# Optimization experiments

Hardware: AMD Instinct MI355X
Metric: run time of the kernel (lower is better)

The kernel has to match this reference:

```python
import jax, jax.numpy as jnp
from jax import lax
import numpy as np

D_MODEL = 1024
BATCH = 8
SEQ = 2048
DEPTH = 2

CTX_LEN = 256
GRID_W = 64
ROPE_BASE = 10000.0
Q_BLOCK = 128
EPS = 1e-6

D_MIX = D_MODEL
SSD_WIDTH = D_MIX // 2
SSD_HEAD_DIM = 64
SSD_HEADS = SSD_WIDTH // SSD_HEAD_DIM
SSD_GROUPS = 2
SSD_STATE = 128
SSD_CHUNK = 128
CONV_K = 5
XBC_DIM = SSD_WIDTH + 2 * SSD_GROUPS * SSD_STATE
GQA_WIDTH = D_MIX // 4
GQA_HEAD_DIM = 64
GQA_HEADS = GQA_WIDTH // GQA_HEAD_DIM
GQA_KV_HEADS = GQA_HEADS // 2
DIFF_WIDTH = D_MIX // 4
DIFF_V_DIM = 64
DIFF_HEADS = DIFF_WIDTH // DIFF_V_DIM
DIFF_QK_DIM = DIFF_V_DIM // 2

IN_SPLITS = (
    ("xbc", XBC_DIM), ("z", SSD_WIDTH), ("dt", 2 * SSD_HEADS),
    ("gq", GQA_HEADS * GQA_HEAD_DIM), ("gk", GQA_KV_HEADS * GQA_HEAD_DIM),
    ("gv", GQA_KV_HEADS * GQA_HEAD_DIM), ("gg", GQA_WIDTH),
    ("dq", 2 * DIFF_HEADS * DIFF_QK_DIM), ("dk", 2 * DIFF_HEADS * DIFF_QK_DIM),
    ("dv", DIFF_HEADS * DIFF_V_DIM), ("dg", DIFF_WIDTH),
)
IN_COLS = sum(s for _, s in IN_SPLITS)


def rmsnorm(x, g):
    xf = x.astype(jnp.float32)
    y = xf * lax.rsqrt(jnp.mean(xf * xf, axis=-1, keepdims=True) + EPS)
    return y.astype(x.dtype) * g


def split_proj(p):
    idx = [int(i) for i in np.cumsum([s for _, s in IN_SPLITS])[:-1]]
    parts = jnp.split(p, idx, axis=-1)
    return {name: part for (name, _), part in zip(IN_SPLITS, parts)}


def axial_angles(row_idx, col_idx, dim):
    quarter = dim // 4
    inv = ROPE_BASE ** (-jnp.arange(quarter, dtype=jnp.float32) / quarter)
    ang_r = row_idx.astype(jnp.float32)[:, None] * inv
    ang_c = col_idx.astype(jnp.float32)[:, None] * inv
    return jnp.concatenate([ang_r, ang_c], axis=-1)


def apply_rope(x, ang):
    half = x.shape[-1] // 2
    xf = x.astype(jnp.float32)
    x1, x2 = xf[..., :half], xf[..., half:]
    cos = jnp.cos(ang)[None, :, None, :]
    sin = jnp.sin(ang)[None, :, None, :]
    out = jnp.concatenate([x1 * cos - x2 * sin, x2 * cos + x1 * sin], axis=-1)
    return out.astype(x.dtype)


def attention(q, k, v):
    b, t, hq, d = q.shape
    g = k.shape[2]
    r = hq // g
    dv = v.shape[-1]
    nb = t // Q_BLOCK
    qb = jnp.moveaxis(q.reshape(b, nb, Q_BLOCK, g, r, d), 1, 0)
    scale = d ** -0.5

    def block(qblk):
        s = jnp.einsum('bqgrd,bsgd->bgrqs', qblk, k).astype(jnp.float32) * scale
        p = jax.nn.softmax(s, axis=-1).astype(v.dtype)
        return jnp.einsum('bgrqs,bsgd->bqgrd', p, v)

    out = lax.map(block, qb)
    return jnp.moveaxis(out, 0, 1).reshape(b, t, hq, dv)


def segsum_exp(cs):
    t = cs.shape[-1]
    diff = cs[..., :, None] - cs[..., None, :]
    mask = jnp.tril(jnp.ones((t, t), dtype=bool))
    return jnp.exp(jnp.where(mask, diff, -jnp.inf))


def ssd_scan(x, dt, a, bm, cm, init_state):
    b, l, h, p = x.shape
    nc = l // SSD_CHUNK
    f = lambda t: t.reshape((b, nc, SSD_CHUNK) + t.shape[2:])
    xd = f(x * dt[..., None])
    a_cum = jnp.cumsum(f(dt * a), axis=2)
    bc, cc = f(bm), f(cm)
    lmat = segsum_exp(jnp.moveaxis(a_cum, -1, 2))
    y_diag = jnp.einsum('bcqhn,bcshn,bchqs,bcshp->bcqhp', cc, bc, lmat, xd)
    decay_states = jnp.exp(a_cum[:, :, -1:, :] - a_cum)
    states = jnp.einsum('bcshn,bcsh,bcshp->bchpn', bc, decay_states, xd)
    chunk_cum = jnp.concatenate(
        [jnp.zeros((b, 1, h), a_cum.dtype), jnp.cumsum(a_cum[:, :, -1, :], axis=1)], axis=1)
    decay_chunk = segsum_exp(jnp.moveaxis(chunk_cum, 1, 2))
    all_states = jnp.concatenate([init_state[:, None].astype(states.dtype), states], axis=1)
    new_states = jnp.einsum('bhzy,byhpn->bzhpn', decay_chunk, all_states)
    states_in, final_state = new_states[:, :-1], new_states[:, -1]
    y_off = jnp.einsum('bcqhn,bchpn,bcqh->bcqhp', cc, states_in, jnp.exp(a_cum))
    return (y_diag + y_off).reshape(b, l, h, p), final_state


def dwconv(u, w, bias):
    out = lax.conv_general_dilated(
        u, w[:, None, :], window_strides=(1,), padding=[(CONV_K // 2, CONV_K // 2)],
        dimension_numbers=('NWC', 'WIO', 'NWC'), feature_group_count=u.shape[-1])
    return out + bias


def ssd_branch(p_l, p_c, conv_w, conv_b, a_log_f, a_log_b, dtb_f, dtb_b, d_skip, norm_g):
    a_f = -jnp.exp(a_log_f.astype(jnp.float32))
    a_b = -jnp.exp(a_log_b.astype(jnp.float32))
    rep = SSD_HEADS // SSD_GROUPS

    def prep(p):
        u = jax.nn.silu(dwconv(p["xbc"], conv_w, conv_b))
        bb, ll = u.shape[:2]
        xs, bs, cs = jnp.split(u, [SSD_WIDTH, SSD_WIDTH + SSD_GROUPS * SSD_STATE], axis=-1)
        xs = xs.reshape(bb, ll, SSD_HEADS, SSD_HEAD_DIM)
        bs = jnp.repeat(bs.reshape(bb, ll, SSD_GROUPS, SSD_STATE), rep, axis=2)
        cs = jnp.repeat(cs.reshape(bb, ll, SSD_GROUPS, SSD_STATE), rep, axis=2)
        dt_raw = p["dt"].astype(jnp.float32)
        dt_f = jax.nn.softplus(dt_raw[..., :SSD_HEADS] + dtb_f.astype(jnp.float32))
        dt_b = jax.nn.softplus(dt_raw[..., SSD_HEADS:] + dtb_b.astype(jnp.float32))
        return xs, bs, cs, dt_f, dt_b

    flip = lambda t: jnp.flip(t, axis=1)
    xc, bc, cc, dcf, dcb = prep(p_c)
    xl, bl, cl, dlf, dlb = prep(p_l)
    zeros = jnp.zeros((xc.shape[0], SSD_HEADS, SSD_HEAD_DIM, SSD_STATE), jnp.float32)
    y_cf, s_f = ssd_scan(xc, dcf, a_f, bc, cc, zeros)
    y_cb, s_b = ssd_scan(flip(xc), flip(dcb), a_b, flip(bc), flip(cc), zeros)
    y_lf, _ = ssd_scan(xl, dlf, a_f, bl, cl, s_f)
    y_lb, _ = ssd_scan(flip(xl), flip(dlb), a_b, flip(bl), flip(cl), s_b)

    def finish(yf, yb_rev, xs, z):
        y = yf + flip(yb_rev) + xs * d_skip[:, None]
        y = y.reshape(y.shape[0], y.shape[1], SSD_WIDTH)
        return rmsnorm(y * jax.nn.silu(z.astype(y.dtype)), norm_g).astype(z.dtype)

    return finish(y_lf, y_lb, xl, p_l["z"]), finish(y_cf, y_cb, xc, p_c["z"])


def gqa_branch(p_l, p_c, ang, q_g, k_g, ctx_out):
    def qkv(p):
        bb, ll = p["gq"].shape[:2]
        q = rmsnorm(p["gq"].reshape(bb, ll, GQA_HEADS, GQA_HEAD_DIM), q_g)
        k = rmsnorm(p["gk"].reshape(bb, ll, GQA_KV_HEADS, GQA_HEAD_DIM), k_g)
        v = p["gv"].reshape(bb, ll, GQA_KV_HEADS, GQA_HEAD_DIM)
        return q, k, v

    def gate(o, p):
        return o.reshape(o.shape[0], o.shape[1], GQA_WIDTH) * jax.nn.silu(p["gg"])

    q_l, k_l, v_l = qkv(p_l)
    q_c, k_c, v_c = qkv(p_c)
    q_l, k_l = apply_rope(q_l, ang), apply_rope(k_l, ang)
    k_all = jnp.concatenate([k_c, k_l], axis=1)
    v_all = jnp.concatenate([v_c, v_l], axis=1)
    y_l = gate(attention(q_l, k_all, v_all), p_l)
    y_c = gate(attention(q_c, k_c, v_c), p_c) if ctx_out else None
    return y_l, y_c


def diff_branch(p_l, p_c, ang, lam_params, norm_g, lam_init, ctx_out):
    lp = lam_params.astype(jnp.float32)
    lam = jnp.exp(jnp.sum(lp[0] * lp[1])) - jnp.exp(jnp.sum(lp[2] * lp[3])) + lam_init

    def qkv(p):
        bb, ll = p["dq"].shape[:2]
        q = p["dq"].reshape(bb, ll, 2 * DIFF_HEADS, DIFF_QK_DIM)
        k = p["dk"].reshape(bb, ll, 2 * DIFF_HEADS, DIFF_QK_DIM)
        v = p["dv"].reshape(bb, ll, DIFF_HEADS, DIFF_V_DIM)
        return q, k, v

    def diff_attend(q, k, v, p):
        o = attention(q[:, :, 0::2], k[:, :, 0::2], v) - lam * attention(q[:, :, 1::2], k[:, :, 1::2], v)
        o = (rmsnorm(o, norm_g) * (1.0 - lam_init)).astype(v.dtype)
        return o.reshape(o.shape[0], o.shape[1], DIFF_WIDTH) * jax.nn.silu(p["dg"])

    q_l, k_l, v_l = qkv(p_l)
    q_c, k_c, v_c = qkv(p_c)
    q_l, k_l = apply_rope(q_l, ang), apply_rope(k_l, ang)
    k_all = jnp.concatenate([k_c, k_l], axis=1)
    v_all = jnp.concatenate([v_c, v_l], axis=1)
    y_l = diff_attend(q_l, k_all, v_all, p_l)
    y_c = diff_attend(q_c, k_c, v_c, p_c) if ctx_out else None
    return y_l, y_c


def setup_inputs(seed: int = 0) -> dict:
    key = jax.random.key(seed)
    ks = jax.random.split(key, 24)
    nrm = jax.random.normal

    def dt_bias(k):
        dt = jnp.exp(jax.random.uniform(k, (DEPTH, SSD_HEADS), minval=float(np.log(1e-3)), maxval=float(np.log(1e-1))))
        return dt + jnp.log(-jnp.expm1(-dt))

    return {
        "x": nrm(ks[0], (BATCH, SEQ, D_MODEL), jnp.float32),
        "c": nrm(ks[1], (BATCH, D_MODEL), jnp.float32),
        "ctx": nrm(ks[2], (BATCH, CTX_LEN, D_MODEL), jnp.float32),
        "c_ctx": nrm(ks[3], (D_MODEL,), jnp.float32),
        "w_mod": nrm(ks[4], (DEPTH, D_MODEL, 3 * D_MODEL), jnp.float32) * (0.5 * D_MODEL ** -0.5),
        "b_mod": 0.01 * nrm(ks[5], (DEPTH, 3 * D_MODEL), jnp.float32),
        "g_pre": 1.0 + 0.02 * nrm(ks[6], (DEPTH, D_MODEL), jnp.float32),
        "g_post": 1.0 + 0.02 * nrm(ks[7], (DEPTH, D_MODEL), jnp.float32),
        "w_in": nrm(ks[8], (DEPTH, D_MODEL, IN_COLS), jnp.float32) * D_MODEL ** -0.5,
        "conv_w": nrm(ks[9], (DEPTH, CONV_K, XBC_DIM), jnp.float32) * CONV_K ** -0.5,
        "conv_b": 0.01 * nrm(ks[10], (DEPTH, XBC_DIM), jnp.float32),
        "a_log_fwd": jnp.log(jax.random.uniform(ks[11], (DEPTH, SSD_HEADS), minval=1.0, maxval=16.0)),
        "a_log_bwd": jnp.log(jax.random.uniform(ks[12], (DEPTH, SSD_HEADS), minval=1.0, maxval=16.0)),
        "dt_bias_fwd": dt_bias(ks[13]),
        "dt_bias_bwd": dt_bias(ks[14]),
        "d_skip": 1.0 + 0.1 * nrm(ks[15], (DEPTH, SSD_HEADS), jnp.float32),
        "ssd_norm_g": 1.0 + 0.02 * nrm(ks[16], (DEPTH, SSD_WIDTH), jnp.float32),
        "q_norm_g": 1.0 + 0.02 * nrm(ks[17], (DEPTH, GQA_HEAD_DIM), jnp.float32),
        "k_norm_g": 1.0 + 0.02 * nrm(ks[18], (DEPTH, GQA_HEAD_DIM), jnp.float32),
        "diff_lambda": 0.1 * nrm(ks[19], (DEPTH, 4, DIFF_QK_DIM), jnp.float32),
        "diff_norm_g": 1.0 + 0.02 * nrm(ks[20], (DEPTH, DIFF_V_DIM), jnp.float32),
        "w_out": nrm(ks[21], (DEPTH, D_MIX, D_MODEL), jnp.float32) * D_MIX ** -0.5,
    }


def reference(x, c, ctx, c_ctx, w_mod, b_mod, g_pre, g_post, w_in, conv_w, conv_b,
              a_log_fwd, a_log_bwd, dt_bias_fwd, dt_bias_bwd, d_skip, ssd_norm_g,
              q_norm_g, k_norm_g, diff_lambda, diff_norm_g, w_out):
    n_lat = x.shape[1]
    ROWS = n_lat // GRID_W
    row_idx = jnp.repeat(jnp.arange(ROWS), GRID_W)
    col_idx = jnp.arange(ROWS * GRID_W) % GRID_W
    ang_g = axial_angles(row_idx, col_idx, GQA_HEAD_DIM)
    ang_d = axial_angles(row_idx, col_idx, DIFF_QK_DIM)

    h, hc = x, ctx
# ... rest of the reference not shown
```

## Files before the change

### kernel.hip

```cpp
#include <hip/hip_runtime.h>
#include <hip/hip_cooperative_groups.h>
#include <cstdio>
namespace cg = cooperative_groups;

#define DI __device__ __forceinline__
#define NT 512
static __device__ __forceinline__ int fresh_tid() { int t = threadIdx.x; asm volatile("" : "+v"(t)); return t; }
typedef unsigned short u16;
typedef __attribute__((ext_vector_type(8))) short bf16x8;
typedef __attribute__((ext_vector_type(4))) short s16x4;
typedef __attribute__((ext_vector_type(16))) float f32x16;
typedef __attribute__((ext_vector_type(4))) float f32x4;
typedef __attribute__((ext_vector_type(2))) __bf16 bf2v;
typedef __attribute__((ext_vector_type(2))) float f2v;
typedef unsigned __attribute__((ext_vector_type(4))) u32x4;

#define MFMA32(a, b, c) __builtin_amdgcn_mfma_f32_32x32x16_bf16((a), (b), (c), 0, 0, 0)
#define MFMA16(a, b, c) __builtin_amdgcn_mfma_f32_16x16x32_bf16((a), (b), (c), 0, 0, 0)

constexpr int LDS_BYTES = 140 * 1024;
constexpr int TT = 2304;
constexpr int RR = 18432;
constexpr int NPAD = 3456;
constexpr float EPS = 1e-6f;
constexpr float LOG2E = 1.4426950408889634f;

constexpr size_t SZ_WIN = (size_t)2 * NPAD * 1024 * 2;
constexpr size_t SZ_WOUT = (size_t)2 * 1024 * 1024 * 2;
constexpr size_t SZ_MOD = (size_t)2 * 9 * 3072 * 4;
constexpr size_t SZ_ROPE = 16384;
constexpr size_t SZ_R1024 = (size_t)RR * 1024 * 2;
constexpr size_t SZ_R512 = (size_t)RR * 512 * 2;
constexpr size_t SZ_R256 = (size_t)RR * 256 * 2;
constexpr size_t OFF_WIN = 0;
constexpr size_t OFF_WOUT = OFF_WIN + SZ_WIN;
constexpr size_t OFF_MOD = OFF_WOUT + SZ_WOUT;
constexpr size_t OFF_ROPE = OFF_MOD + SZ_MOD;
constexpr size_t OFF_U = OFF_ROPE + SZ_ROPE;
constexpr size_t OFF_XBC = OFF_U + SZ_R1024;
constexpr size_t OFF_Z = OFF_XBC + SZ_R1024;
constexpr size_t OFF_DT = OFF_Z + SZ_R512;
constexpr size_t SZ_DT = (size_t)RR * 16 * 4;
constexpr size_t OFF_Q = OFF_DT + SZ_DT;
constexpr size_t SZ_Q = (size_t)8 * 4 * TT * 64 * 2;
constexpr size_t OFF_K = OFF_Q + SZ_Q;
constexpr size_t SZ_K = (size_t)8 * 2 * TT * 64 * 2;
constexpr size_t OFF_VT = OFF_K + SZ_K;
constexpr size_t OFF_DQ = OFF_VT + SZ_K;
constexpr size_t SZ_DQ = (size_t)8 * 8 * TT * 32 * 2;
constexpr size_t OFF_DK = OFF_DQ + SZ_DQ;
constexpr size_t OFF_DVT = OFF_DK + SZ_DQ;
constexpr size_t SZ_DVT = (size_t)8 * 4 * 64 * TT * 2;
constexpr size_t OFF_GG = OFF_DVT + SZ_DVT;
constexpr size_t OFF_DG = OFF_GG + SZ_R256;
constexpr size_t OFF_CC = OFF_DG + SZ_R256;
constexpr size_t OFF_CUMF = OFF_CC + SZ_R256;
constexpr size_t SZ_CUM = (size_t)RR * 8 * 4;
constexpr size_t OFF_CUMB = OFF_CUMF + SZ_CUM;
constexpr size_t OFF_SLOC = OFF_CUMB + SZ_CUM;
constexpr size_t SZ_ST = (size_t)2 * 8 * 18 * 8 * 8192 * 2;
constexpr size_t OFF_OPART = OFF_SLOC + SZ_ST;
constexpr size_t OFF_HB = OFF_OPART + SZ_DT;
constexpr size_t SZ_HB = (size_t)8 * 2048 * 1024 * 2;
constexpr size_t OFF_BAR = OFF_HB + SZ_HB;
constexpr size_t WS_END = OFF_BAR + 16384;
static_assert(SZ_ST <= (OFF_GG - OFF_Q), "Stin must fit in the q/k/v region");
static_assert(WS_END <= (size_t)256 * 1024 * 1024, "workspace");

struct Params {
  const float* in[22];
  float* out;
  unsigned char* ws;
};

struct WS {
  u16 *WinT, *WoutT, *U, *Ycat, *XBC, *Obuf, *Z, *Q, *K, *Vt, *DQ, *DK, *DVt, *GG, *DG, *Cc, *Sloc, *Stin;
  float *mod, *DT, *cumF, *cumB, *Opart;
  float2 *ropeG, *ropeD;
};

DI unsigned pk(float a, float b) { f2v v = {a, b}; return __builtin_bit_cast(unsigned, __builtin_convertvector(v, bf2v)); }
DI u16 f2bf(float a) { return (u16)(pk(a, 0.f) & 0xffffu); }
DI float bf2f(u16 b) { return __uint_as_float(((unsigned)b) << 16); }
DI float bflo(unsigned u) { return __uint_as_float(u << 16); }
DI float bfhi(unsigned u) { return __uint_as_float(u & 0xffff0000u); }
DI float silu(float x) { return x / (1.f + __expf(-x)); }
DI float softplus(float x) { return fmaxf(x, 0.f) + log1pf(__expf(-fabsf(x))); }
DI float fexp2(float x) { return __builtin_amdgcn_exp2f(x); }

DI void store64(u16* dst, const float (&v)[64]) {
#pragma unroll
  for (int i = 0; i < 8; ++i) {
    uint4 u;
    u.x = pk(v[8 * i], v[8 * i + 1]); u.y = pk(v[8 * i + 2], v[8 * i + 3]);
    u.z = pk(v[8 * i + 4], v[8 * i + 5]); u.w = pk(v[8 * i + 6], v[8 * i + 7]);
    ((uint4*)dst)[i] = u;
  }
}

struct GRegs { u32x4 a0, a1, a2, a3, b0, b1; };
DI void g_load(GRegs& R, const u16* ag, const u16* bg, int k0) {
  constexpr size_t K = 1024;
  R.a0 = *(const u32x4*)(ag + k0);
  R.a1 = *(const u32x4*)(ag + 64 * K + k0);
  R.a2 = *(const u32x4*)(ag + 128 * K + k0);
  R.a3 = *(const u32x4*)(ag + 192 * K + k0);
  R.b0 = *(const u32x4*)(bg + k0);
  R.b1 = *(const u32x4*)(bg + 64 * K + k0);
}
DI void g_store(const GRegs& R, u16* as, u16* bs) {
  *(u32x4*)(as) = R.a0;
  *(u32x4*)(as + 64 * 72) = R.a1;
  *(u32x4*)(as + 128 * 72) = R.a2;
  *(u32x4*)(as + 192 * 72) = R.a3;
  *(u32x4*)(bs) = R.b0;
  *(u32x4*)(bs + 64 * 72) = R.b1;
}
DI void g_compute(const u16* as, const u16* bs, f32x16 (&acc)[2][2]) {
#pragma unroll
  for (int ks = 0; ks < 4; ++ks) {
    bf16x8 a0 = *(const bf16x8*)(as + 16 * ks);
    bf16x8 a1 = *(const bf16x8*)(as + 32 * 72 + 16 * ks);
    bf16x8 b0 = *(const bf16x8*)(bs + 16 * ks);
    bf16x8 b1 = *(const bf16x8*)(bs + 32 * 72 + 16 * ks);
    acc[0][0] = MFMA32(a0, b0, acc[0][0]);
    acc[0][1] = MFMA32(a0, b1, acc[0][1]);
    acc[1][0] = MFMA32(a1, b0, acc[1][0]);
    acc[1][1] = MFMA32(a1, b1, acc[1][1]);
  }
}
constexpr int G_LDK = 72;
constexpr int G_CST = 132;
DI void gemm_tile_to_lds(const u16* __restrict__ A, const u16* __restrict__ Bt, int m0, int n0, unsigned char* lds) {
  constexpr int K = 1024;
  u16* As = (u16*)lds;
  u16* Bs = (u16*)(lds + 2 * 256 * G_LDK * 2);
  const int tid = fresh_tid(), lane = tid & 63, w = tid >> 6;
  const int r = lane & 31, h = lane >> 5;
  const int wm = w >> 1, wn = w & 1;
  const int arow = tid >> 3, akc = tid & 7;
  const u16* ag = A + (size_t)(m0 + arow) * K + akc * 8;
  const u16* bg = Bt + (size_t)(n0 + arow) * K + akc * 8;
  f32x16 acc[2][2];
#pragma unroll
  for (int i = 0; i < 2; ++i)
#pragma unroll
    for (int j = 0; j < 2; ++j)
#pragma unroll
      for (int e = 0; e < 16; ++e) acc[i][j][e] = 0.f;
  GRegs R0, R1;
  g_load(R0, ag, bg, 0);
  g_load(R1, ag, bg, 64);
  g_store(R0, As + arow * G_LDK + akc * 8, Bs + arow * G_LDK + akc * 8);
  __syncthreads();
  const u16* as0 = As + (64 * wm + r) * G_LDK + 8 * h;
  const u16* bs0 = Bs + (64 * wn + r) * G_LDK + 8 * h;
  for (int kt2 = 0; kt2 < 16; kt2 += 2) {
    if (kt2 + 2 < 16) g_load(R0, ag, bg, (kt2 + 2) * 64);
    g_compute(as0, bs0, acc);
    g_store(R1, As + 256 * G_LDK + arow * G_LDK + akc * 8, Bs + 128 * G_LDK + arow * G_LDK + akc * 8);
    __syncthreads();
    if (kt2 + 3 < 16) g_load(R1, ag, bg, (kt2 + 3) * 64);
    g_compute(as0 + 256 * G_LDK, bs0 + 128 * G_LDK, acc);
    if (kt2 + 2 < 16) g_store(R0, As + arow * G_LDK + akc * 8, Bs + arow * G_LDK + akc * 8);
    __syncthreads();
  }
  float* Cst = (float*)lds;
#pragma unroll
  for (int i = 0; i < 2; ++i)
#pragma unroll
    for (int j = 0; j < 2; ++j)
#pragma unroll
      for (int e = 0; e < 16; ++e) {
        const int row = 64 * wm + 32 * i + (e & 3) + 8 * (e >> 2) + 4 * h;
        Cst[row * G_CST + 64 * wn + 32 * j + r] = acc[i][j][e];
      }
  __syncthreads();
}

DI void load_row64(const unsigned char* lds, float (&v)[64]) {
  const int tid = fresh_tid();
  const float* src = (const float*)lds + (tid >> 1) * G_CST + (tid & 1) * 64;
#pragma unroll
  for (int i = 0; i < 16; ++i) {
    float4 f = ((const float4*)src)[i];
    v[4 * i] = f.x; v[4 * i + 1] = f.y; v[4 * i + 2] = f.z; v[4 * i + 3] = f.w;
  }
}

DI void store_tile_transposed(const unsigned char* lds, u16* vt, int t0) {
  const int tid = fresh_tid();
  const int col = tid & 127, rg = tid >> 7;
  const float* src = (const float*)lds + (rg * 64) * G_CST + col;
  u16* dst = vt + (size_t)col * TT + t0 + rg * 64;
#pragma unroll
  for (int i = 0; i < 8; ++i) {
    float f[8];
#pragma unroll
    for (int k = 0; k < 8; ++k) f[k] = src[(8 * i + k) * G_CST];
    uint4 u;
    u.x = pk(f[0], f[1]); u.y = pk(f[2], f[3]); u.z = pk(f[4], f[5]); u.w = pk(f[6], f[7]);
    ((uint4*)dst)[i] = u;
  }
}

DI void inproj_epi(const Params& P, const WS& W, int l, int R, int nt, int half, float (&v)[64]) {
  const int b = R / TT;
  const int t = R - b * TT;
  if (nt < 8) {
    store64(W.XBC + (size_t)R * 1024 + nt * 128 + half * 64, v);
  } else if (nt < 12) {
    store64(W.Z + (size_t)R * 512 + (nt - 8) * 128 + half * 64, v);
  } else if (nt < 15) {
    const bool isq = nt < 14;
    const float* g = (isq ? P.in[17] : P.in[18]) + l * 64;
    float ss = 0.f;
#pragma unroll
    for (int j = 0; j < 64; ++j) ss += v[j] * v[j];
    const float rn = rsqrtf(ss * (1.f / 64.f) + EPS);
#pragma unroll
    for (int j = 0; j < 64; ++j) { if ((j & 15) == 0) __builtin_amdgcn_sched_barrier(0); v[j] = v[j] * rn * g[j]; }
    if (t >= 256) {
      const int pos = t - 256, ri = pos >> 6, ci = pos & 63;
#pragma unroll
      for (int i = 0; i < 32; ++i) {
        if ((i & 7) == 0) __builtin_amdgcn_sched_barrier(0);
        const float2 cs = (i < 16) ? W.ropeG[ri * 16 + i] : W.ropeG[ci * 16 + (i - 16)];
        const float x1 = v[i], x2 = v[i + 32];
        v[i] = x1 * cs.x - x2 * cs.y;
        v[i + 32] = x2 * cs.x + x1 * cs.y;
      }
    }
    if (isq) {
      const float sc = 0.125f * LOG2E;
#pragma unroll
      for (int j = 0; j < 64; ++j) v[j] *= sc;
      const int head = (nt - 12) * 2 + half;
      store64(W.Q + ((size_t)(b * 4 + head) * TT + t) * 64, v);
    } else {
      store64(W.K + ((size_t)(b * 2 + half) * TT + t) * 64, v);
    }
  } else if (nt == 15) {
    u16* dst = W.Vt + ((size_t)(b * 2 + half) * 64) * TT + t;
#pragma unroll
    for (int j = 0; j < 64; ++j) { if ((j & 7) == 0) __builtin_amdgcn_sched_barrier(0); dst[(size_t)j * TT] = f2bf(v[j]); }
  } else if (nt < 18) {
#pragma unroll
    for (int j = 0; j < 64; ++j) v[j] = silu(v[j]);
    store64(W.GG + (size_t)R * 256 + (nt - 16) * 128 + half * 64, v);
  } else if (nt < 22) {
    const bool isq = nt < 20;
    const int mbase = (nt - (isq ? 18 : 20)) * 4 + half * 2;
    if (t >= 256) {
      const int pos = t - 256, ri = pos >> 6, ci = pos & 63;
#pragma unroll
      for (int mm = 0; mm < 2; ++mm)
#pragma unroll
        for (int i = 0; i < 16; ++i) {
          if ((i & 7) == 0) __builtin_amdgcn_sched_barrier(0);
          const float2 cs = (i < 8) ? W.ropeD[ri * 8 + i] : W.ropeD[ci * 8 + (i - 8)];
          const float x1 = v[32 * mm + i], x2 = v[32 * mm + i + 16];
          v[32 * mm + i] = x1 * cs.x - x2 * cs.y;
          v[32 * mm + i + 16] = x2 * cs.x + x1 * cs.y;
        }
    }
    if (isq) {
      const float sc = 0.17677669529663687f * LOG2E;
#pragma unroll
      for (int j = 0; j < 64; ++j) v[j] *= sc;
    }
    u16* base = isq ? W.DQ : W.DK;
#pragma unroll
    for (int mm = 0; mm < 2; ++mm) {
      u16* dst = base + ((size_t)(b * 8 + mbase + mm) * TT + t) * 32;
#pragma unroll
      for (int i = 0; i < 4; ++i) {
        uint4 u;
        u.x = pk(v[32 * mm + 8 * i], v[32 * mm + 8 * i + 1]); u.y = pk(v[32 * mm + 8 * i + 2], v[32 * mm + 8 * i + 3]);
        u.z = pk(v[32 * mm + 8 * i + 4], v[32 * mm + 8 * i + 5]); u.w = pk(v[32 * mm + 8 * i + 6], v[32 * mm + 8 * i + 7]);
        ((uint4*)dst)[i] = u;
      }
    }
  } else if (nt < 24) {
    const int head = (nt - 22) * 2 + half;
    u16* dst = W.DVt + ((size_t)(b * 4 + head) * 64) * TT + t;
#pragma unroll
    for (int j = 0; j < 64; ++j) { if ((j & 7) == 0) __builtin_amdgcn_sched_barrier(0); dst[(size_t)j * TT] = f2bf(v[j]); }
  } else if (nt < 26) {
#pragma unroll
    for (int j = 0; j < 64; ++j) v[j] = silu(v[j]);
    store64(W.DG + (size_t)R * 256 + (nt - 24) * 128 + half * 64, v);
  } else if (nt == 26) {
    if (half == 0) {
      const float* bf = P.in[13] + l * 8;
      const float* bb = P.in[14] + l * 8;
#pragma unroll
      for (int j = 0; j < 16; ++j) {
        const float x = v[j] + (j < 8 ? bf[j] : bb[j - 8]);
        W.DT[(size_t)R * 16 + j] = softplus(x);
      }
    }
  }
}

template <int D, bool BOUNDED>
DI void attn_core(const u16* __restrict__ Qh, const u16* __restrict__ Kh, const u16* __restrict__ Vth, int q0, int nkeys,
                  float bound, unsigned char* lds, f32x16 (&O)[2], float& lout) {
  constexpr int KP = D + 8;
  constexpr int KS = D / 16;
  u16* Ks = (u16*)lds;
  constexpr int VP = 68;
  u16* Vs = (u16*)(lds + 2 * 64 * 72 * 2);
  const int tid = fresh_tid(), lane = tid & 63, w = tid >> 6;
  const int r = lane & 31, h = lane >> 5;
  bf16x8 qf[KS];
  {
    const u16* qp = Qh + (size_t)(q0 + 32 * w + r) * D + 8 * h;
#pragma unroll
    for (int ks = 0; ks < KS; ++ks) qf[ks] = *(const bf16x8*)(qp + 16 * ks);
  }
#pragma unroll
  for (int e = 0; e < 16; ++e) { O[0][e] = 0.f; O[1][e] = 0.f; }
  float m = BOUNDED ? bound : 0.f, lsum = 0.f;
  const int krow = (D == 64) ? (tid >> 3) : (tid >> 2);
  const int kc = (D == 64) ? (tid & 7) : (tid & 3);
  const bool kact = (D == 64) ? true : (tid < 256);
  const int vrow = tid >> 3, vc = tid & 7;
  const u16* kg = Kh + (size_t)krow * D + kc * 8;
  const u16* vg = Vth + (size_t)vrow * TT + vc * 8;
  u32x4 rk0 = (u32x4){0u, 0u, 0u, 0u}, rk1 = rk0, rv0, rv1;
  const int nk = nkeys >> 6;
  if (kact) rk0 = *(const u32x4*)kg;
  rv0 = *(const u32x4*)vg;
  __builtin_amdgcn_s_waitcnt(0x0F70);
  if (kact) *(u32x4*)&Ks[krow * KP + kc * 8] = rk0;
  { const u32x4 t_ = rv0; *(uint2*)&Vs[vrow * VP + vc * 8] = make_uint2(t_.x, t_.y); *(uint2*)&Vs[vrow * VP + vc * 8 + 4] = make_uint2(t_.z, t_.w); }
  if (kact) rk1 = *(const u32x4*)(kg + (size_t)64 * D);
  rv1 = *(const u32x4*)(vg + 64);
  __syncthreads();
  for (int kt2 = 0; kt2 < nk; kt2 += 2) {
#pragma unroll
  for (int ph = 0; ph < 2; ++ph) {
    const int kt = kt2 + ph;
    const int cur = ph;
    {
      const int tx = min(kt + 2, nk - 1);
      if (ph == 0) {
        if (kact) rk0 = *(const u32x4*)(kg + (size_t)tx * 64 * D);
        rv0 = *(const u32x4*)(vg + tx * 64);
      } else {
        if (kact) rk1 = *(const u32x4*)(kg + (size_t)tx * 64 * D);
        rv1 = *(const u32x4*)(vg + tx * 64);
      }
    }
    __builtin_amdgcn_sched_barrier(0);
    const u16* ks_ = Ks + cur * 64 * KP + r * KP + 8 * h;
    bf16x8 kf0[KS], kf1[KS];
#pragma unroll
    for (int ks = 0; ks < KS; ++ks) {
      kf0[ks] = *(const bf16x8*)(ks_ + 16 * ks);
      kf1[ks] = *(const bf16x8*)(ks_ + 32 * KP + 16 * ks);
    }
    const u16* vs_ = Vs + cur * 64 * VP + r * VP + 4 * h;
    bf16x8 vf[8];
#pragma unroll
    for (int s = 0; s < 2; ++s)
#pragma unroll
      for (int dt = 0; dt < 2; ++dt) {
        const u16* vp = vs_ + dt * 32 * VP + 16 * s;
        s16x4 lo = *(const s16x4*)vp;
        s16x4 hi = *(const s16x4*)(vp + 8);
        vf[s * 2 + dt] = __builtin_shufflevector(lo, hi, 0, 1, 2, 3, 4, 5, 6, 7);
      }
    __builtin_amdgcn_sched_barrier(0);
    f32x16 S[2];
    {
      const float nm = -m;
#pragma unroll
      for (int e = 0; e < 16; ++e) { S[0][e] = nm; S[1][e] = nm; }
    }
#pragma unroll
    for (int ks = 0; ks < KS; ++ks) {
      S[0] = MFMA32(kf0[ks], qf[ks], S[0]);
      S[1] = MFMA32(kf1[ks], qf[ks], S[1]);
    }
    __builtin_amdgcn_sched_barrier(0);
#pragma unroll
    for (int s = 0; s < 2; ++s)
#pragma unroll
      for (int dt = 0; dt < 2; ++dt) {
        const u16* vp = vs_ + dt * 32 * VP + 32 + 16 * s;
        s16x4 lo = *(const s16x4*)vp;
        s16x4 hi = *(const s16x4*)(vp + 8);
        vf[(2 + s) * 2 + dt] = __builtin_shufflevector(lo, hi, 0, 1, 2, 3, 4, 5, 6, 7);
      }
    __builtin_amdgcn_sched_barrier(0);
    if (!BOUNDED) {
      float t0 = fmaxf(fmaxf(S[0][0], S[0][1]), S[0][2]);
      float t1 = fmaxf(fmaxf(S[1][0], S[1][1]), S[1][2]);
#pragma unroll
      for (int e = 3; e < 15; e += 2) { t0 = fmaxf(fmaxf(t0, S[0][e]), S[0][e + 1]); t1 = fmaxf(fmaxf(t1, S[1][e]), S[1][e + 1]); }
      float tm = fmaxf(fmaxf(t0, t1), fmaxf(S[0][15], S[1][15]));
      tm = fmaxf(tm, __shfl_xor(tm, 32));
      const bool first = (kt == 0);
      if (first || __any(tm > 0.f)) {
        const float adj = first ? tm : fmaxf(tm, 0.f);
        const float alpha = first ? 1.f : fexp2(-adj);
        m += adj;
        lsum *= alpha;
#pragma unroll
        for (int e = 0; e < 16; ++e) { O[0][e] *= alpha; O[1][e] *= alpha; S[0][e] -= adj; S[1][e] -= adj; }
      }
    }
    float rs = 0.f;
#pragma unroll
    for (int e = 0; e < 16; ++e) { S[0][e] = fexp2(S[0][e]); rs += S[0][e]; }
#pragma unroll
    for (int e = 0; e < 16; ++e) { S[1][e] = fexp2(S[1][e]); rs += S[1][e]; }
    lsum += rs;
#pragma unroll
    for (int t2 = 0; t2 < 2; ++t2)
#pragma unroll
      for (int s = 0; s < 2; ++s) {
        uint4 pu;
        pu.x = pk(S[t2][8 * s], S[t2][8 * s + 1]); pu.y = pk(S[t2][8 * s + 2], S[t2][8 * s + 3]);
        pu.z = pk(S[t2][8 * s + 4], S[t2][8 * s + 5]); pu.w = pk(S[t2][8 * s + 6], S[t2][8 * s + 7]);
        const bf16x8 pb = __builtin_bit_cast(bf16x8, pu);
        O[0] = MFMA32(vf[(t2 * 2 + s) * 2 + 0], pb, O[0]);
        O[1] = MFMA32(vf[(t2 * 2 + s) * 2 + 1], pb, O[1]);
      }
    if (kt + 1 < nk) {
      const int nx = cur ^ 1;
      if (kact) *(u32x4*)&Ks[nx * 64 * KP + krow * KP + kc * 8] = (ph == 0) ? rk1 : rk0;
      { const u32x4 t_ = (ph == 0) ? rv1 : rv0; *(uint2*)&Vs[nx * 64 * VP + vrow * VP + vc * 8] = make_uint2(t_.x, t_.y); *(uint2*)&Vs[nx * 64 * VP + vrow * VP + vc * 8 + 4] = make_uint2(t_.z, t_.w); }
    }
    __syncthreads();
  }
  }
  lout = lsum + __shfl_xor(lsum, 32);
}

DI void gqa_unit(const WS& W, const float* qg, const float* kg_, int b, int head, int qb, unsigned char* lds) {
  const int tid = fresh_tid(), lane = tid & 63, w = tid >> 6, r = lane & 31, h = lane >> 5;
  const int q0 = qb * 256;
  const int nkeys = (qb == 0) ? 256 : TT;
  f32x16 O[2];
  float l;
  float bound;
  {
    float gq = fabsf(qg[lane]), gk = fabsf(kg_[lane]);
#pragma unroll
    for (int d = 32; d >= 1; d >>= 1) { gq = fmaxf(gq, __shfl_xor(gq, d)); gk = fmaxf(gk, __shfl_xor(gk, d)); }
    bound = 8.f * LOG2E * gq * gk * 1.02f + 0.25f;
  }
  attn_core<64, true>(W.Q + (size_t)(b * 4 + head) * TT * 64, W.K + (size_t)(b * 2 + (head >> 1)) * TT * 64,
                      W.Vt + (size_t)(b * 2 + (head >> 1)) * 64 * TT, q0, nkeys, bound, lds, O, l);
  const float il = 1.f / l;
  const size_t Rr = (size_t)b * TT + q0 + 32 * w + r;
#pragma unroll
  for (int dt = 0; dt < 2; ++dt)
#pragma unroll
    for (int i4 = 0; i4 < 4; ++i4) {
      const int dv = 32 * dt + 8 * i4 + 4 * h;
      const uint2 g = *(const uint2*)(W.GG + Rr * 256 + head * 64 + dv);
      uint2 o;
      o.x = pk(O[dt][4 * i4] * il * bflo(g.x), O[dt][4 * i4 + 1] * il * bfhi(g.x));
      o.y = pk(O[dt][4 * i4 + 2] * il * bflo(g.y), O[dt][4 * i4 + 3] * il * bfhi(g.y));
      *(uint2*)(W.Ycat + Rr * 1024 + 512 + head * 64 + dv) = o;
    }
}

DI void diff_unit(const Params& P, const WS& W, int l, int b, int hh, int qb, unsigned char* lds) {
  const int tid = fresh_tid(), lane = tid & 63, w = tid >> 6, r = lane & 31, h = lane >> 5;
  const int q0 = qb * 256;
  const int nkeys = (qb == 0) ? 256 : TT;
  const float lam_init = (l == 0) ? 0.2f : 0.35550906759f;
  float lam;
  {
    const float* lp = P.in[19] + l * 128;
    float s1 = (lane < 32) ? lp[lane] * lp[32 + lane] : 0.f;
    float s2 = (lane < 32) ? lp[64 + lane] * lp[96 + lane] : 0.f;
#pragma unroll
    for (int d = 32; d >= 1; d >>= 1) { s1 += __shfl_xor(s1, d); s2 += __shfl_xor(s2, d); }
    lam = __expf(s1) - __expf(s2) + lam_init;
  }
  f32x16 O1[2], O2[2];
  float l1, l2;
  const u16* vt = W.DVt + (size_t)(b * 4 + hh) * 64 * TT;
  attn_core<32, false>(W.DQ + (size_t)(b * 8 + 2 * hh) * TT * 32, W.DK + (size_t)(b * 8 + 2 * hh) * TT * 32, vt, q0, nkeys, 0.f, lds, O1, l1);
  attn_core<32, false>(W.DQ + (size_t)(b * 8 + 2 * hh + 1) * TT * 32, W.DK + (size_t)(b * 8 + 2 * hh + 1) * TT * 32, vt, q0, nkeys, 0.f, lds, O2, l2);
  const float i1 = 1.f / l1, i2 = lam / l2;
  float ss = 0.f;
#pragma unroll
  for (int dt = 0; dt < 2; ++dt)
#pragma unroll
    for (int e = 0; e < 16; ++e) {
      const float o = O1[dt][e] * i1 - O2[dt][e] * i2;
      O1[dt][e] = o;
      ss += o * o;
    }
  ss += __shfl_xor(ss, 32);
  const float rn = rsqrtf(ss * (1.f / 64.f) + EPS) * (1.f - lam_init);
  const float* ng = P.in[20] + l * 64;
  const size_t Rr = (size_t)b * TT + q0 + 32 * w + r;
#pragma unroll
  for (int dt = 0; dt < 2; ++dt)
#pragma unroll
    for (int i4 = 0; i4 < 4; ++i4) {
      const int dv = 32 * dt + 8 * i4 + 4 * h;
      const uint2 g = *(const uint2*)(W.DG + Rr * 256 + hh * 64 + dv);
      const float4 n4 = *(const float4*)(ng + dv);
      uint2 o;
      o.x = pk(O1[dt][4 * i4] * rn * n4.x * bflo(g.x), O1[dt][4 * i4 + 1] * rn * n4.y * bfhi(g.x));
      o.y = pk(O1[dt][4 * i4 + 2] * rn * n4.z * bflo(g.y), O1[dt][4 * i4 + 3] * rn * n4.w * bfhi(g.y));
      *(uint2*)(W.Ycat + Rr * 1024 + 768 + hh * 64 + dv) = o;
    }
}

DI void ssd_xload(uint2 (&raw)[8], const u16* src, int tb, int seg_lo, int seg_hi) {
#pragma unroll
  for (int i = 0; i < 8; ++i) {
    const int t = tb - 2 + i;
    const int tc = min(max(t, seg_lo), seg_hi - 1);
    uint2 v = *(const uint2*)(src + (size_t)tc * 1024);
    if (t < seg_lo || t >= seg_hi) v = make_uint2(0u, 0u);
    raw[i] = v;
  }
}
constexpr int S_LD = 136;
DI void ssd_local_unit(const Params& P, const WS& W, int l, int b, int c, int g, int h_lo, int h_hi, unsigned char* lds) {
  const int tid = fresh_tid(), lane = tid & 63, w = tid >> 6;
  u16* BsT = (u16*)lds;
  u16* Bs = (u16*)(lds + 34816);
  u16* Cs = (u16*)(lds + 69632);
  u16* xT = (u16*)(lds + 34816);
  u16* xsF = (u16*)(lds + 52224);
  u16* xsB = (u16*)(lds + 69632);
  float* cumF = (float*)(lds + 104448);
  float* cumB = cumF + 512;
  float* dtF = cumB + 512;
  float* dtB = dtF + 512;
  const size_t Rc0 = (size_t)b * TT + c * 128;
  const int seg_lo = (c < 2) ? 0 : 256;
  const int seg_hi = (c < 2) ? 256 : TT;
  const float* conv_w = P.in[9] + (size_t)l * 5 * 1024;
  const float* conv_b = P.in[10] + (size_t)l * 1024;
  const int cqB = lane;
  const bool isB = cqB < 32;
  const int ch0 = isB ? 4 * cqB : 4 * (cqB - 32);
  float4 wjB[5];
  float4 biasB;
  uint2 rawB[20];
  {
    const int col = (isB ? 512 : 768) + g * 128 + ch0;
#pragma unroll
    for (int j = 0; j < 5; ++j) wjB[j] = *(const float4*)(conv_w + j * 1024 + col);
    biasB = *(const float4*)(conv_b + col);
    const u16* src = W.XBC + (size_t)b * TT * 1024 + col;
    const int tb = c * 128 + 16 * w;
#pragma unroll
    for (int i = 0; i < 20; ++i) {
      const int t = tb - 2 + i;
      const int tc = min(max(t, seg_lo), seg_hi - 1);
      uint2 v = *(const uint2*)(src + (size_t)tc * 1024);
      if (t < seg_lo || t >= seg_hi) v = make_uint2(0u, 0u);
      rawB[i] = v;
    }
  }
  uint2 xraw[8];
  ssd_xload(xraw, W.XBC + (size_t)b * TT * 1024 + (g * 4 + h_lo) * 64 + 4 * (tid & 15), c * 128 + 4 * (tid >> 4), seg_lo, seg_hi);
  float4 xw[5], xbias;
  {
    const int col = (g * 4 + h_lo) * 64 + 4 * (tid & 15);
#pragma unroll
    for (int j = 0; j < 5; ++j) xw[j] = *(const float4*)(conv_w + j * 1024 + col);
    xbias = *(const float4*)(conv_b + col);
  }
  {
    const int hh = w & 3, dir = w >> 2, hg = g * 4 + hh;
    const float a = -__expf((dir ? P.in[12] : P.in[11])[l * 8 + hg]);
    const float d0 = W.DT[(Rc0 + 2 * lane) * 16 + dir * 8 + hg];
    const float d1 = W.DT[(Rc0 + 2 * lane + 1) * 16 + dir * 8 + hg];
    const float a0 = d0 * a, a1 = d1 * a;
    float v = a0 + a1;
    float c0, c1;
    if (dir == 0) {
#pragma unroll
      for (int d = 1; d < 64; d <<= 1) { const float t = __shfl_up(v, d); if (lane >= d) v += t; }
      c0 = v - a1; c1 = v;
    } else {
#pragma unroll
      for (int d = 1; d < 64; d <<= 1) { const float t = __shfl_down(v, d); if (lane + d < 64) v += t; }
      c0 = v; c1 = v - a0;
    }
    float* lc = cumF + dir * 512 + hh * 128 + 2 * lane;
    lc[0] = c0; lc[1] = c1;
    lc[1024] = d0; lc[1025] = d1;
    float* gc = W.cumF + (size_t)dir * ((size_t)RR * 8) + (Rc0 + 2 * lane) * 8 + hg;
    gc[0] = c0; gc[8] = c1;
  }
  {
    float y[4][16];
#pragma unroll
    for (int s2 = 0; s2 < 16; ++s2) {
      float a0 = biasB.x, a1 = biasB.y, a2 = biasB.z, a3 = biasB.w;
#pragma unroll
      for (int j = 0; j < 5; ++j) {
        const uint2 v = rawB[s2 + j];
        a0 += wjB[j].x * bflo(v.x); a1 += wjB[j].y * bfhi(v.x); a2 += wjB[j].z * bflo(v.y); a3 += wjB[j].w * bfhi(v.y);
      }
      y[0][s2] = silu(a0); y[1][s2] = silu(a1); y[2][s2] = silu(a2); y[3][s2] = silu(a3);
    }
    const int s0 = 16 * w;
    if (isB) {
#pragma unroll
      for (int s2 = 0; s2 < 16; ++s2) {
        uint2 o; o.x = pk(y[0][s2], y[1][s2]); o.y = pk(y[2][s2], y[3][s2]);
        *(uint2*)&Bs[(s0 + s2) * S_LD + ch0] = o;
      }
#pragma unroll
      for (int ch = 0; ch < 4; ++ch) {
        uint4 u0, u1;
        u0.x = pk(y[ch][0], y[ch][1]); u0.y = pk(y[ch][2], y[ch][3]); u0.z = pk(y[ch][4], y[ch][5]); u0.w = pk(y[ch][6], y[ch][7]);
        u1.x = pk(y[ch][8], y[ch][9]); u1.y = pk(y[ch][10], y[ch][11]); u1.z = pk(y[ch][12], y[ch][13]); u1.w = pk(y[ch][14], y[ch][15]);
        *(uint4*)&BsT[(ch0 + ch) * S_LD + s0] = u0;
        *(uint4*)&BsT[(ch0 + ch) * S_LD + s0 + 8] = u1;
      }
    } else {
#pragma unroll
      for (int s2 = 0; s2 < 16; ++s2) {
        uint2 o; o.x = pk(y[0][s2], y[1][s2]); o.y = pk(y[2][s2], y[3][s2]);
        *(uint2*)&Cs[(s0 + s2) * S_LD + ch0] = o;
        *(uint2*)(W.Cc + (Rc0 + s0 + s2) * 256 + g * 128 + ch0) = o;
      }
    }
  }
  __syncthreads();
  const int c16 = lane & 15, q = lane >> 4;
  f32x4 G[8];
#pragma unroll
  for (int st = 0; st < 8; ++st) G[st] = (f32x4){0.f, 0.f, 0.f, 0.f};
#pragma unroll
  for (int ks = 0; ks < 4; ++ks) {
    const bf16x8 bfrag = *(const bf16x8*)&Cs[(16 * w + c16) * S_LD + 32 * ks + 8 * q];
#pragma unroll
    for (int st = 0; st < 8; ++st) {
      const bf16x8 afrag = *(const bf16x8*)&Bs[(16 * st + c16) * S_LD + 32 * ks + 8 * q];
      G[st] = MFMA16(afrag, bfrag, G[st]);
    }
  }
  __syncthreads();
  for (int hh = h_lo; hh < h_hi; ++hh) {
    const int hg = g * 4 + hh;
    {
      const int cq = tid & 15, tg = tid >> 4;
      const int col = hg * 64 + 4 * cq;
      float4 wj[5];
#pragma unroll
      for (int j = 0; j < 5; ++j) wj[j] = xw[j];
      const float4 bias = xbias;
      (void)col;
      const float cF_end = cumF[hh * 128 + 127], cB_end = cumB[hh * 128];
      float y[4][4], ff[4], fb[4];
#pragma unroll
      for (int s2 = 0; s2 < 4; ++s2) {
        float a0 = bias.x, a1 = bias.y, a2 = bias.z, a3 = bias.w;
#pragma unroll
        for (int j = 0; j < 5; ++j) {
          const uint2 v = xraw[s2 + j];
          a0 += wj[j].x * bflo(v.x); a1 += wj[j].y * bfhi(v.x); a2 += wj[j].z * bflo(v.y); a3 += wj[j].w * bfhi(v.y);
        }
        y[0][s2] = silu(a0); y[1][s2] = silu(a1); y[2][s2] = silu(a2); y[3][s2] = silu(a3);
        const int sI = 4 * tg + s2;
        ff[s2] = dtF[hh * 128 + sI] * __expf(cF_end - cumF[hh * 128 + sI]);
        fb[s2] = dtB[hh * 128 + sI] * __expf(cB_end - cumB[hh * 128 + sI]);
      }
#pragma unroll
      for (int ch = 0; ch < 4; ++ch) {
        const int p = 4 * cq + ch;
        uint2 o;
        o.x = pk(y[ch][0], y[ch][1]); o.y = pk(y[ch][2], y[ch][3]);
        *(uint2*)&xT[p * S_LD + 4 * tg] = o;
        o.x = pk(y[ch][0] * ff[0], y[ch][1] * ff[1]); o.y = pk(y[ch][2] * ff[2], y[ch][3] * ff[3]);
        *(uint2*)&xsF[p * S_LD + 4 * tg] = o;
        o.x = pk(y[ch][0] * fb[0], y[ch][1] * fb[1]); o.y = pk(y[ch][2] * fb[2], y[ch][3] * fb[3]);
        *(uint2*)&xsB[p * S_LD + 4 * tg] = o;
      }
      if (hh + 1 < h_hi) {
        ssd_xload(xraw, W.XBC + (size_t)b * TT * 1024 + (hg + 1) * 64 + 4 * cq, c * 128 + 4 * tg, seg_lo, seg_hi);
        const int coln = (hg + 1) * 64 + 4 * cq;
#pragma unroll
        for (int j = 0; j < 5; ++j) xw[j] = *(const float4*)(conv_w + j * 1024 + coln);
        xbias = *(const float4*)(conv_b + coln);
      }
    }
    __syncthreads();
    {
      const int t = 16 * w + c16;
      const float cF_t = cumF[hh * 128 + t], cB_t = cumB[hh * 128 + t];
      const float Dh = P.in[15][l * 8 + hg];
      f32x4 Y[4];
#pragma unroll
      for (int pt = 0; pt < 4; ++pt) Y[pt] = (f32x4){0.f, 0.f, 0.f, 0.f};
#pragma unroll
      for (int m = 0; m < 4; ++m) {
        __builtin_amdgcn_sched_barrier(0);
        float mv[8];
#pragma unroll
        for (int jj = 0; jj < 2; ++jj) {
          const int st = 2 * m + jj;
          const int sb = 16 * st + 4 * q;
          const float4 cf4 = *(const float4*)&cumF[hh * 128 + sb];
          const float4 df4 = *(const float4*)&dtF[hh * 128 + sb];
          const float4 cb4 = *(const float4*)&cumB[hh * 128 + sb];
          const float4 db4 = *(const float4*)&dtB[hh * 128 + sb];
          const float cfv[4] = {cf4.x, cf4.y, cf4.z, cf4.w}, dfv[4] = {df4.x, df4.y, df4.z, df4.w};
          const float cbv[4] = {cb4.x, cb4.y, cb4.z, cb4.w}, dbv[4] = {db4.x, db4.y, db4.z, db4.w};
#pragma unroll
          for (int i = 0; i < 4; ++i) {
            const int s = sb + i;
            const float ef = (s <= t) ? __expf(cF_t - cfv[i]) * dfv[i] : 0.f;
            const float eb = (s >= t) ? __expf(cB_t - cbv[i]) * dbv[i] : 0.f;
            mv[4 * jj + i] = G[st][i] * (ef + eb) + ((s == t) ? Dh : 0.f);
          }
        }
        uint4 mu;
        mu.x = pk(mv[0], mv[1]); mu.y = pk(mv[2], mv[3]); mu.z = pk(mv[4], mv[5]); mu.w = pk(mv[6], mv[7]);
        const bf16x8 Mf = __builtin_bit_cast(bf16x8, mu);
#pragma unroll
        for (int pt = 0; pt < 4; ++pt) {
          const u16* xp = xT + (16 * pt + c16) * S_LD + 32 * m + 4 * q;
          s16x4 lo = *(const s16x4*)xp;
          s16x4 hi = *(const s16x4*)(xp + 16);
          const bf16x8 af = __builtin_shufflevector(lo, hi, 0, 1, 2, 3, 4, 5, 6, 7);
          Y[pt] = MFMA16(af, Mf, Y[pt]);
        }
      }
#pragma unroll
      for (int pt = 0; pt < 4; ++pt) {
        uint2 o;
        o.x = pk(Y[pt][0], Y[pt][1]); o.y = pk(Y[pt][2], Y[pt][3]);
// ... 590 lines not shown
```

Measured before the change: 1.265 ms.

## Double attention key/value tile to 128 keys per barrier in attn_core

The shared attention core now stages 128 keys of K and V per LDS buffer instead of 64, and processes them as two 64-key sub-steps inside each pipeline phase. This halves the number of __syncthreads and LDS store rounds per key sweep and issues more global loads per prefetch. In exchange it needs more registers for prefetch buffers and more LDS, and requires nkeys to be a multiple of 256 for the two-phase loop. For the D=32 path the second K load is dropped, so it relies on the 512-thread layout covering 128 rows.

Result: no change. 1.264 ms (-0.1%).

```diff
diff --git a/kernel.hip b/kernel.hip
--- a/kernel.hip
+++ b/kernel.hip
@@ -308,9 +308,11 @@
                   float bound, unsigned char* lds, f32x16 (&O)[2], float& lout) {
   constexpr int KP = D + 8;
   constexpr int KS = D / 16;
+  constexpr int VP = 132;
+  constexpr int KST = 128 * KP;
+  constexpr int VST = 64 * VP;
   u16* Ks = (u16*)lds;
-  constexpr int VP = 68;
-  u16* Vs = (u16*)(lds + 2 * 64 * 72 * 2);
+  u16* Vs = (u16*)(lds + 2 * 128 * 72 * 2);
   const int tid = fresh_tid(), lane = tid & 63, w = tid >> 6;
   const int r = lane & 31, h = lane >> 5;
   bf16x8 qf[KS];
@@ -324,19 +326,23 @@
   float m = BOUNDED ? bound : 0.f, lsum = 0.f;
   const int krow = (D == 64) ? (tid >> 3) : (tid >> 2);
   const int kc = (D == 64) ? (tid & 7) : (tid & 3);
-  const bool kact = (D == 64) ? true : (tid < 256);
   const int vrow = tid >> 3, vc = tid & 7;
   const u16* kg = Kh + (size_t)krow * D + kc * 8;
   const u16* vg = Vth + (size_t)vrow * TT + vc * 8;
-  u32x4 rk0 = (u32x4){0u, 0u, 0u, 0u}, rk1 = rk0, rv0, rv1;
-  const int nk = nkeys >> 6;
-  if (kact) rk0 = *(const u32x4*)kg;
-  rv0 = *(const u32x4*)vg;
+  u16* kl = Ks + krow * KP + kc * 8;
+  u16* vl = Vs + vrow * VP + vc * 8;
+  u32x4 rk0a, rk0b, rv0a, rv0b, rk1a, rk1b, rv1a, rv1b;
+  rk0b = (u32x4){0u, 0u, 0u, 0u}; rk1b = rk0b;
+#define A_LOAD(KA, KB, VA, VB, T) { KA = *(const u32x4*)(kg + (size_t)(T) * 128 * D); if (D == 64) KB = *(const u32x4*)(kg + (size_t)(T) * 128 * D + 64 * D); \
+                                    VA = *(const u32x4*)(vg + (T) * 128); VB = *(const u32x4*)(vg + (T) * 128 + 64); }
+#define A_ST8(P, V) { const u32x4 t_ = (V); *(uint2*)(P) = make_uint2(t_.x, t_.y); *(uint2*)((P) + 4) = make_uint2(t_.z, t_.w); }
+#define A_STORE(KA, KB, VA, VB, ST) { *(u32x4*)(kl + (ST) * KST) = KA; if (D == 64) *(u32x4*)(kl + (ST) * KST + 64 * KP) = KB; \
+                                      A_ST8(vl + (ST) * VST, VA) A_ST8(vl + (ST) * VST + 64, VB) }
+  const int nk = nkeys >> 7;
+  A_LOAD(rk0a, rk0b, rv0a, rv0b, 0)
   __builtin_amdgcn_s_waitcnt(0x0F70);
-  if (kact) *(u32x4*)&Ks[krow * KP + kc * 8] = rk0;
-  { const u32x4 t_ = rv0; *(uint2*)&Vs[vrow * VP + vc * 8] = make_uint2(t_.x, t_.y); *(uint2*)&Vs[vrow * VP + vc * 8 + 4] = make_uint2(t_.z, t_.w); }
-  if (kact) rk1 = *(const u32x4*)(kg + (size_t)64 * D);
-  rv1 = *(const u32x4*)(vg + 64);
+  A_STORE(rk0a, rk0b, rv0a, rv0b, 0)
+  A_LOAD(rk1a, rk1b, rv1a, rv1b, 1)
   __syncthreads();
   for (int kt2 = 0; kt2 < nk; kt2 += 2) {
 #pragma unroll
@@ -345,23 +351,20 @@
     const int cur = ph;
     {
       const int tx = min(kt + 2, nk - 1);
-      if (ph == 0) {
-        if (kact) rk0 = *(const u32x4*)(kg + (size_t)tx * 64 * D);
-        rv0 = *(const u32x4*)(vg + tx * 64);
-      } else {
-        if (kact) rk1 = *(const u32x4*)(kg + (size_t)tx * 64 * D);
-        rv1 = *(const u32x4*)(vg + tx * 64);
-      }
+      if (ph == 0) A_LOAD(rk0a, rk0b, rv0a, rv0b, tx)
+      else A_LOAD(rk1a, rk1b, rv1a, rv1b, tx)
     }
     __builtin_amdgcn_sched_barrier(0);
-    const u16* ks_ = Ks + cur * 64 * KP + r * KP + 8 * h;
+#pragma unroll 1
+    for (int sub = 0; sub < 2; ++sub) {
+    const u16* ks_ = Ks + cur * KST + (64 * sub + r) * KP + 8 * h;
     bf16x8 kf0[KS], kf1[KS];
 #pragma unroll
     for (int ks = 0; ks < KS; ++ks) {
       kf0[ks] = *(const bf16x8*)(ks_ + 16 * ks);
       kf1[ks] = *(const bf16x8*)(ks_ + 32 * KP + 16 * ks);
     }
-    const u16* vs_ = Vs + cur * 64 * VP + r * VP + 4 * h;
+    const u16* vs_ = Vs + cur * VST + r * VP + 64 * sub + 4 * h;
     bf16x8 vf[8];
 #pragma unroll
     for (int s = 0; s < 2; ++s)
@@ -402,7 +405,7 @@
       for (int e = 3; e < 15; e += 2) { t0 = fmaxf(fmaxf(t0, S[0][e]), S[0][e + 1]); t1 = fmaxf(fmaxf(t1, S[1][e]), S[1][e + 1]); }
       float tm = fmaxf(fmaxf(t0, t1), fmaxf(S[0][15], S[1][15]));
       tm = fmaxf(tm, __shfl_xor(tm, 32));
-      const bool first = (kt == 0);
+      const bool first = (kt == 0) && (sub == 0);
       if (first || __any(tm > 0.f)) {
         const float adj = first ? tm : fmaxf(tm, 0.f);
         const float alpha = first ? 1.f : fexp2(-adj);
@@ -429,14 +432,17 @@
         O[0] = MFMA32(vf[(t2 * 2 + s) * 2 + 0], pb, O[0]);
         O[1] = MFMA32(vf[(t2 * 2 + s) * 2 + 1], pb, O[1]);
       }
+    }
     if (kt + 1 < nk) {
-      const int nx = cur ^ 1;
-      if (kact) *(u32x4*)&Ks[nx * 64 * KP + krow * KP + kc * 8] = (ph == 0) ? rk1 : rk0;
-      { const u32x4 t_ = (ph == 0) ? rv1 : rv0; *(uint2*)&Vs[nx * 64 * VP + vrow * VP + vc * 8] = make_uint2(t_.x, t_.y); *(uint2*)&Vs[nx * 64 * VP + vrow * VP + vc * 8 + 4] = make_uint2(t_.z, t_.w); }
+      if (ph == 0) A_STORE(rk1a, rk1b, rv1a, rv1b, 1)
+      else A_STORE(rk0a, rk0b, rv0a, rv0b, 0)
     }
     __syncthreads();
   }
   }
+#undef A_LOAD
+#undef A_ST8
+#undef A_STORE
   lout = lsum + __shfl_xor(lsum, 32);
 }
 
```
